# Optimization experiments

Measured on AMD Instinct MI355X. Metric: run time of the kernel, lower is better.

Reference implementation:

```python
import jax, jax.numpy as jnp
from jax import lax

D_MODEL = 1024
BATCH = 16
SEQ = 256
DEPTH = 4
DEC_BATCH = 8
DEC_SEQ = 4096
PAST_LEN = 512

GRID_W = 64
N_MIXERS = 3
N_LAYERS_A = (DEPTH + 2) // 3
N_LAYERS_B = (DEPTH + 1) // 3
N_LAYERS_C = DEPTH // 3
D_FF = 4 * D_MODEL
N_MOD = 6
RMS_EPS = 1e-6
ROPE_BASE = 10000.0
NEG_INF = -1e30

ATT_HEADS = 16
ATT_KV_HEADS = 4
ATT_HEAD_DIM = 64
ATT_GROUPS = ATT_HEADS // ATT_KV_HEADS
ATT_QKV_W = (ATT_HEADS + 2 * ATT_KV_HEADS) * ATT_HEAD_DIM
WINDOW = 128
BLOCK = 128

RET_HEADS = 4
RET_DK = 256
RET_DV = 512
RET_CHUNK = 128
RET_IN_W = 2 * RET_HEADS * RET_DK + 2 * RET_HEADS * RET_DV

D_RNN = 1024
LRU_BLOCKS = 8
LRU_BW = D_RNN // LRU_BLOCKS
CONV_W = 4
LRU_C = 8.0


def rms_norm(x, g):
    xf = x.astype(jnp.float32)
    y = xf * lax.rsqrt(jnp.mean(xf * xf, axis=-1, keepdims=True) + RMS_EPS)
    return (y * g.astype(jnp.float32)).astype(x.dtype)


def modulation(cvec, w_ada, b_ada):
    m = jax.nn.silu(cvec) @ w_ada + b_ada
    return jnp.split(m[:, None, :], N_MOD, axis=-1)


def modulate(x, g, shift, scale):
    return rms_norm(x, g) * (1.0 + scale) + shift


def grid_positions(T):
    rows = T // GRID_W
    row = jnp.repeat(jnp.arange(rows, dtype=jnp.int32), GRID_W)
    col = jnp.tile(jnp.arange(GRID_W, dtype=jnp.int32), rows)
    return row, col


def rope_1d(x, pos):
    half = x.shape[-1] // 2
    inv = ROPE_BASE ** (-jnp.arange(half, dtype=jnp.float32) / half)
    ang = pos.astype(jnp.float32)[:, None] * inv[None, :]
    cos = jnp.cos(ang)[:, None, :]
    sin = jnp.sin(ang)[:, None, :]
    xf = x.astype(jnp.float32)
    x1, x2 = xf[..., :half], xf[..., half:]
    return jnp.concatenate([x1 * cos - x2 * sin, x2 * cos + x1 * sin], axis=-1).astype(x.dtype)


def axial_rope(x):
    row, col = grid_positions(x.shape[1])
    h = x.shape[-1] // 2
    return jnp.concatenate([rope_1d(x[..., :h], row), rope_1d(x[..., h:], col)], axis=-1)


def attn_project(h, w_in, q_gain, k_gain):
    B, T, _ = h.shape
    qkv = h @ w_in
    q_end = ATT_HEADS * ATT_HEAD_DIM
    k_end = q_end + ATT_KV_HEADS * ATT_HEAD_DIM
    q = rms_norm(qkv[..., :q_end].reshape(B, T, ATT_HEADS, ATT_HEAD_DIM), q_gain)
    k = rms_norm(qkv[..., q_end:k_end].reshape(B, T, ATT_KV_HEADS, ATT_HEAD_DIM), k_gain)
    v = qkv[..., k_end:].reshape(B, T, ATT_KV_HEADS, ATT_HEAD_DIM)
    return q, k, v


def sink_column(sink, B, Q):
    s = sink.astype(jnp.float32).reshape(ATT_KV_HEADS, ATT_GROUPS)[None, :, :, None, None]
    return jnp.broadcast_to(s, (B, ATT_KV_HEADS, ATT_GROUPS, Q, 1))


def context_attention(q, k, v, sink):
    B, L, H, d = q.shape
    qg = q.reshape(B, L, ATT_KV_HEADS, ATT_GROUPS, d)
    s = jnp.einsum('bqhgd,bkhd->bhgqk', qg, k, preferred_element_type=jnp.float32) * (d ** -0.5)
    p = jax.nn.softmax(jnp.concatenate([s, sink_column(sink, B, L)], axis=-1), axis=-1)[..., :L]
    o = jnp.einsum('bhgqk,bkhd->bqhgd', p.astype(v.dtype), v)
    return o.reshape(B, L, H, d)


def latent_window_attention(q, k, v, k_ctx, v_ctx, sink):
    B, T, H, d = q.shape
    L = k_ctx.shape[1]
    nb = T // BLOCK
    span = BLOCK + 2 * WINDOW
    scale = d ** -0.5
    qg = q.reshape(B, T, ATT_KV_HEADS, ATT_GROUPS, d)
    pad = ((0, 0), (WINDOW, WINDOW), (0, 0), (0, 0))
    kp = jnp.pad(k, pad)
    vp = jnp.pad(v, pad)
    rel = jnp.arange(span)[None, :] - WINDOW - jnp.arange(BLOCK)[:, None]
    near = jnp.abs(rel) <= WINDOW
    sink_col = sink_column(sink, B, BLOCK)

    def one_block(n):
        start = n * BLOCK
        qb = lax.dynamic_slice_in_dim(qg, start, BLOCK, axis=1)
        kb = lax.dynamic_slice_in_dim(kp, start, span, axis=1)
        vb = lax.dynamic_slice_in_dim(vp, start, span, axis=1)
        kpos = start - WINDOW + jnp.arange(span)
        valid = near & ((kpos >= 0) & (kpos < T))[None, :]
        s_lat = jnp.einsum('bqhgd,bkhd->bhgqk', qb, kb, preferred_element_type=jnp.float32) * scale
        s_lat = jnp.where(valid, s_lat, NEG_INF)
        s_ctx = jnp.einsum('bqhgd,bkhd->bhgqk', qb, k_ctx, preferred_element_type=jnp.float32) * scale
        p = jax.nn.softmax(jnp.concatenate([s_lat, s_ctx, sink_col], axis=-1), axis=-1).astype(v.dtype)
        o = (jnp.einsum('bhgqk,bkhd->bqhgd', p[..., :span], vb)
             + jnp.einsum('bhgqk,bkhd->bqhgd', p[..., span:span + L], v_ctx))
        return o.reshape(B, BLOCK, H, d)

    out = lax.map(one_block, jnp.arange(nb))
    return jnp.moveaxis(out, 0, 1).reshape(B, T, H, d)


def retention_scan(q, k, v, log_gamma, s0, inclusive):
    B, T, H, dk = q.shape
    dv = v.shape[-1]
    C = RET_CHUNK
    nc = T // C
    qc = q.reshape(B, nc, C, H, dk)
    kc = k.reshape(B, nc, C, H, dk)
    vc = v.reshape(B, nc, C, H, dv)
    lg = log_gamma.astype(jnp.float32)
    idx = jnp.arange(C, dtype=jnp.float32)
    diff = idx[:, None] - idx[None, :]
    mask = (diff >= 0) if inclusive else (diff > 0)
    decay = jnp.where(mask[None], jnp.exp(lg[:, None, None] * jnp.maximum(diff, 0.0)[None]), 0.0)
    scores = jnp.einsum('bnihd,bnjhd->bnhij', qc, kc, preferred_element_type=jnp.float32) * decay
    o_intra = jnp.einsum('bnhij,bnjhe->bnihe', scores, vc)
    w_state = jnp.exp(lg[:, None] * (C - 1.0 - idx)[None, :])
    w_query = jnp.exp(lg[:, None] * (idx + 1.0)[None, :])
    gamma_chunk = jnp.exp(lg * C)[None, :, None, None]

    def step(s, blk):
        qn, kn, vn = blk
        o_cross = jnp.einsum('bihd,hi,bhde->bihe', qn, w_query, s)
        kv = jnp.einsum('bjhd,hj,bjhe->bhde', kn, w_state, vn)
        return gamma_chunk * s + kv, o_cross

    s_fin, o_cross = lax.scan(step, s0.astype(jnp.float32),
                              (jnp.moveaxis(qc, 1, 0), jnp.moveaxis(kc, 1, 0), jnp.moveaxis(vc, 1, 0)))
    o = o_intra + jnp.moveaxis(o_cross, 0, 1)
    return o.reshape(B, T, H, dv), s_fin


def retention_mixer(h, w_in, w_out, gn_gain, log_decay, s0_f, s0_b, rotate):
    B, T, _ = h.shape
    proj = h @ w_in
    e1 = RET_HEADS * RET_DK
    e2 = 2 * e1
    e3 = e2 + RET_HEADS * RET_DV
    q = proj[..., :e1].reshape(B, T, RET_HEADS, RET_DK)
    k = proj[..., e1:e2].reshape(B, T, RET_HEADS, RET_DK)
    v = proj[..., e2:e3].reshape(B, T, RET_HEADS, RET_DV)
    g = proj[..., e3:]
    if rotate:
        q, k = axial_rope(q), axial_rope(k)
    k = k * (RET_DK ** -0.5)
    o_f, s_f = retention_scan(q, k, v, log_decay[0], s0_f, True)
    o_b, s_b = retention_scan(jnp.flip(q, 1), jnp.flip(k, 1), jnp.flip(v, 1), log_decay[1], s0_b, False)
    o = o_f + jnp.flip(o_b, 1)
    mu = jnp.mean(o, axis=-1, keepdims=True)
    var = jnp.mean(jnp.square(o - mu), axis=-1, keepdims=True)
    o = ((o - mu) * lax.rsqrt(var + RMS_EPS)).reshape(B, T, RET_HEADS * RET_DV) * gn_gain.astype(jnp.float32)
    y = (jax.nn.silu(g) * o.astype(h.dtype)) @ w_out
    return y, s_f, s_b


def centred_depthwise_conv(x, w, b):
    left = CONV_W // 2
    right = CONV_W - 1 - left
    y = lax.conv_general_dilated(x, w[:, None, :], window_strides=(1,), padding=[(left, right)],
                                 dimension_numbers=('NWC', 'WIO', 'NWC'), feature_group_count=x.shape[-1])
    return y + b


def _linear_combine(left, right):
    a_l, u_l = left
    a_r, u_r = right
    return a_l * a_r, a_r * u_l + u_r


def rglru_scan(xc, w_r, b_r, w_i, b_i, lam, h0):
    B, T, _ = xc.shape
    xf = xc.astype(jnp.float32)
    xb = xf.reshape(B, T, LRU_BLOCKS, LRU_BW)
    r = jax.nn.sigmoid(jnp.einsum('btnc,ncd->btnd', xb, w_r.astype(jnp.float32)).reshape(B, T, D_RNN) + b_r)
    i = jax.nn.sigmoid(jnp.einsum('btnc,ncd->btnd', xb, w_i.astype(jnp.float32)).reshape(B, T, D_RNN) + b_i)
    log_a = -LRU_C * r * jax.nn.softplus(-lam.astype(jnp.float32))
    a = jnp.exp(log_a)
    u = jnp.sqrt(-jnp.expm1(2.0 * log_a)) * (i * xf)
    u = u.at[:, 0].add(a[:, 0] * h0.astype(jnp.float32))
    _, hs = lax.associative_scan(_linear_combine, (a, u), axis=1)
    return hs, hs[:, -1]


def lru_mixer(h, w_in, conv_w, conv_b, w_r, b_r, w_i, b_i, lam, w_out, h0_f, h0_b):
    proj = h @ w_in
    gate, xr = proj[..., :D_RNN], proj[..., D_RNN:]
    xc = centred_depthwise_conv(xr, conv_w, conv_b)
    h_f, s_f = rglru_scan(xc, w_r[0], b_r[0], w_i[0], b_i[0], lam[0], h0_f)
    h_b, s_b = rglru_scan(jnp.flip(xc, 1), w_r[1], b_r[1], w_i[1], b_i[1], lam[1], h0_b)
    rec = (h_f + jnp.flip(h_b, 1)).astype(h.dtype)
    y = (jax.nn.gelu(gate) * rec) @ w_out
    return y, s_f, s_b


def sq_relu_mlp(h, w_up, w_down):
    return jnp.square(jax.nn.relu(h @ w_up)) @ w_down


def setup_inputs(seed: int = 0) -> dict:
    key = jax.random.key(seed)
    ks = iter(jax.random.split(key, 48))
    D = D_MODEL

    def nrm(shape, scale):
        return jax.random.normal(next(ks), shape, jnp.float32) * scale

    ret_base = jnp.log1p(-(2.0 ** (-5.0 - jnp.arange(RET_HEADS, dtype=jnp.float32))))
    u = jax.random.uniform(next(ks), (N_LAYERS_C, 2, D_RNN), jnp.float32, 0.9, 0.999)
    return {
        'x_prompt': nrm((BATCH, SEQ, D), 1.0),
        'x_sample': nrm((DEC_BATCH, DEC_SEQ, D), 1.0),
        'cache_attn_k': nrm((DEC_BATCH, N_LAYERS_A, PAST_LEN, ATT_KV_HEADS, ATT_HEAD_DIM), 1.0),
        'cache_attn_v': nrm((DEC_BATCH, N_LAYERS_A, PAST_LEN, ATT_KV_HEADS, ATT_HEAD_DIM), 1.0),
# ... rest of the reference not shown
```

## Files before the change

kernel.hip:

```cpp
#include <hip/hip_runtime.h>
#include <hip/hip_cooperative_groups.h>
#include <cstdio>
#include <cstdint>
namespace cg = cooperative_groups;

#define LAS __attribute__((address_space(3)))
typedef unsigned short bf16_t;
typedef short bf16x8 __attribute__((ext_vector_type(8)));
typedef short s16x4 __attribute__((ext_vector_type(4)));
typedef float f32x4 __attribute__((ext_vector_type(4)));
typedef float f32x2 __attribute__((ext_vector_type(2)));
typedef float f32x16 __attribute__((ext_vector_type(16)));
typedef unsigned u32x4 __attribute__((ext_vector_type(4)));
typedef unsigned u32x2 __attribute__((ext_vector_type(2)));

#define LOG2E 1.4426950408889634f
constexpr int DM = 1024, NPROMPT = 4096, MTOK = 36864, DFF = 4096;
constexpr size_t MiB = 1u << 20;
constexpr size_t WS_MOD = 1 * MiB;
constexpr size_t WS_WUP = 2 * MiB, WS_WDN = 10 * MiB, WS_WIN = 18 * MiB, WS_WOUT = 26 * MiB, WS_WX = 30 * MiB, WS_WX2 = 32 * MiB;
constexpr size_t WS_CK = 34 * MiB, WS_CV = 38 * MiB;
constexpr size_t WS_A = 44 * MiB;
constexpr size_t WS_H = 440 * MiB;
constexpr size_t WS_AQ = 44 * MiB, WS_AK = 116 * MiB, WS_AV = 134 * MiB, WS_AO = 152 * MiB;
// ... 109 lines not shown
            const char* a3 = a2 + kstep; const char* b3 = b2 + kstep;
            PG8_LDB(B0, 0, 0); PG8_LDB(B1, 0, 1); PG8_SCHED; PG8_LDA(At, 0, 0); PG8_STAGE(PG8_SA(1, 1), a1 + hA, voffA);
            PG8_WAIT_V(8); PG8_WAIT_L(0); PG8_BAR; PG8_MMA(0, 0, At, B0); PG8_MMA(0, 1, At, B1); PG8_BAR; PG8_SCHED;
            PG8_LDA(At, 0, 1); PG8_STAGE(PG8_SB(0, 0), b2, voffB); PG8_STAGE(PG8_SB(0, 1), b2 + hB, voffB); PG8_STAGE(PG8_SA(0, 0), a2, voffA);
            PG8_WAIT_V(8); PG8_WAIT_L(0); PG8_BAR; PG8_MMA(1, 0, At, B0); PG8_MMA(1, 1, At, B1); PG8_BAR; PG8_SCHED;
            PG8_LDB(B0, 1, 0); PG8_LDB(B1, 1, 1); PG8_SCHED; PG8_LDA(At, 1, 0); PG8_STAGE(PG8_SA(0, 1), a2 + hA, voffA);
            PG8_WAIT_V(8); PG8_WAIT_L(0); PG8_BAR; PG8_MMA(0, 0, At, B0); PG8_MMA(0, 1, At, B1); PG8_BAR; PG8_SCHED;
            PG8_LDA(At, 1, 1); PG8_STAGE(PG8_SB(1, 0), b3, voffB); PG8_STAGE(PG8_SB(1, 1), b3 + hB, voffB); PG8_STAGE(PG8_SA(1, 0), a3, voffA);
            PG8_WAIT_V(8); PG8_WAIT_L(0); PG8_BAR; PG8_MMA(1, 0, At, B0); PG8_MMA(1, 1, At, B1); PG8_BAR; PG8_SCHED;
        }
        if (wr == 0) PG8_BAR;
        E(acc, cur, wr, wc, fr, fq);
        if (!has_next) break;
#pragma unroll
        for (int a = 0; a < 2; ++a)
#pragma unroll
            for (int b = 0; b < 2; ++b)
#pragma unroll
                for (int m = 0; m < 4; ++m)
#pragma unroll
                    for (int n = 0; n < 2; ++n) acc[a][b][m][n] = (f32x4){0.f, 0.f, 0.f, 0.f};
        cur = nxt; cA = nA; cB = nB; ++ui; cnt = cur.kq >= 0 ? ntq : nt;
        if (wr == 1) PG8_BAR;
    }
    PG8_WAIT_V(0);
    PG8_BAR;
#undef PG8_SA
#undef PG8_SB
#undef PG8_STAGE
#undef PG8_LDA
#undef PG8_LDB
#undef PG8_MMA
#undef PG8_WAIT_V
#undef PG8_WAIT_L
#undef PG8_BAR
#undef PG8_SCHED
}

template <int ACT> struct EpiStore {
    static constexpr bool PERM = true;
    bf16_t* O; int ldc;
    __device__ __forceinline__ void operator()(const f32x4 (&acc)[2][2][4][2], const Unit& u, int wr, int wc, int fr, int fq) const {
        fr = launder(fr); fq = launder(fq);
        const int row0 = u.pm * BM + wr * 64 + fr, col0 = u.pn * BM + wc * 32 + 8 * fq;
#pragma unroll
        for (int ai = 0; ai < 2; ++ai)
#pragma unroll
            for (int m = 0; m < 4; ++m) { bf16_t* rowp = O + (size_t)(row0 + ai * HALF + m * 16) * ldc + col0;
#pragma unroll
                for (int bj = 0; bj < 2; ++bj) { f32x4 v0 = acc[ai][bj][m][0], v1 = acc[ai][bj][m][1];
                    if (ACT == 2) {
#pragma unroll
                        for (int e = 0; e < 4; ++e) { const float a = fmaxf(v0[e], 0.f), b = fmaxf(v1[e], 0.f); v0[e] = a * a; v1[e] = b * b; } }
                    u32x4 w; w.x = cvt_pk_bf16(v0[0], v0[1]); w.y = cvt_pk_bf16(v0[2], v0[3]); w.z = cvt_pk_bf16(v1[0], v1[1]); w.w = cvt_pk_bf16(v1[2], v1[3]);
                    *(u32x4*)(rowp + bj * HALF) = w; } asm volatile("" ::: "memory"); }
    }
};
struct EpiResid {
    static constexpr bool PERM = true;
    float* x; const float* gate; float* part;
    __device__ __forceinline__ void operator()(const f32x4 (&acc)[2][2][4][2], const Unit& u, int wr, int wc, int fr, int fq) const {
        fr = launder(fr); fq = launder(fq);
        const int row0 = u.pm * BM + wr * 64 + fr, col0 = u.pn * BM + wc * 32 + 8 * fq;
        if (u.kq >= 0) {
#pragma unroll
            for (int ai = 0; ai < 2; ++ai)
#pragma unroll
                for (int m = 0; m < 4; ++m) { float* rowp = part + ((size_t)u.kq * 4096 + (row0 + ai * HALF + m * 16 - 32768)) * DM + col0;
#pragma unroll
                    for (int bj = 0; bj < 2; ++bj)
#pragma unroll
                        for (int n = 0; n < 2; ++n) *(f32x4*)(rowp + bj * HALF + 4 * n) = acc[ai][bj][m][n]; }
            return;
        }
        const float* gp = gate + (size_t)modidx(u.pm * BM) * 6144 + col0;
        f32x4 gv[2][2];
#pragma unroll
        for (int bj = 0; bj < 2; ++bj)
#pragma unroll
            for (int n = 0; n < 2; ++n) gv[bj][n] = *(const f32x4*)(gp + bj * HALF + 4 * n);
#pragma unroll
        for (int ai = 0; ai < 2; ++ai)
#pragma unroll
            for (int m = 0; m < 4; ++m) { float* rowp = x + (size_t)(row0 + ai * HALF + m * 16) * DM + col0;
#pragma unroll
                for (int bj = 0; bj < 2; ++bj)
#pragma unroll
                    for (int n = 0; n < 2; ++n) { f32x4* p = (f32x4*)(rowp + bj * HALF + 4 * n); *p = *p + gv[bj][n] * acc[ai][bj][m][n]; }
                asm volatile("" ::: "memory"); }
    }
};
__device__ __forceinline__ void st4(bf16_t* p, const f32x4 v) { u32x2 w; w.x = cvt_pk_bf16(v[0], v[1]); w.y = cvt_pk_bf16(v[2], v[3]); *(u32x2*)p = w; }
struct EpiAttnQKV {
    static constexpr bool PERM = false;
    bf16_t *q, *k, *v; float *nk, *nv; const float *qg, *kg; int slot;
    __device__ __forceinline__ void operator()(const f32x4 (&acc)[2][2][4][2], const Unit& u, int wr, int wc, int fr, int fq) const {
        fr = launder(fr); fq = launder(fq);
        const int pn = u.pn;
#pragma unroll
        for (int ai = 0; ai < 2; ++ai)
#pragma unroll
            for (int m = 0; m < 4; ++m) {
                const int r = u.pm * BM + ai * HALF + wr * 64 + m * 16 + fr;
                f32x4 v00 = acc[ai][0][m][0], v01 = acc[ai][0][m][1], v10 = acc[ai][1][m][0], v11 = acc[ai][1][m][1];
                if (pn < 5) {
                    float ss = 0.f;
#pragma unroll
                    for (int e = 0; e < 4; ++e) ss += v00[e] * v00[e] + v01[e] * v01[e] + v10[e] * v10[e] + v11[e] * v11[e];
                    ss += __shfl_xor(ss, 16); ss += __shfl_xor(ss, 32);
                    const float rs = rsqrtf(ss * (1.f / 64.f) + 1e-6f);
                    const float* gn = (pn < 4 ? qg : kg) + 4 * fq;
                    v00 = v00 * rs * *(const f32x4*)(gn); v01 = v01 * rs * *(const f32x4*)(gn + 16); v10 = v10 * rs * *(const f32x4*)(gn + 32); v11 = v11 * rs * *(const f32x4*)(gn + 48);
                    if (r >= NPROMPT) {
                        const int t = (r - NPROMPT) & 4095; const float rp = (float)(t >> 6), cp = (float)(t & 63);
#pragma unroll
                        for (int e = 0; e < 4; ++e) {
                            const float inv = __builtin_amdgcn_exp2f(-(float)(4 * fq + e) * (13.287712379549449f / 16.f)); float c, s;
                            rope_cs(rp, inv, c, s); { const float x1 = v00[e], x2 = v01[e]; v00[e] = x1 * c - x2 * s; v01[e] = x2 * c + x1 * s; }
                            rope_cs(cp, inv, c, s); { const float x1 = v10[e], x2 = v11[e]; v10[e] = x1 * c - x2 * s; v11[e] = x2 * c + x1 * s; }
                        }
                    }
                }
                if (pn < 4) {
                    bf16_t* d = q + (size_t)r * 1024 + (4 * pn + wc) * 64 + 4 * fq;
                    constexpr float QS = 0.125f * LOG2E; st4(d, v00 * QS); st4(d + 16, v01 * QS); st4(d + 32, v10 * QS); st4(d + 48, v11 * QS);
                } else {
                    bf16_t* d = (pn == 4 ? k : v) + (size_t)r * 256 + wc * 64 + 4 * fq;
                    st4(d, v00); st4(d + 16, v01); st4(d + 32, v10); st4(d + 48, v11);
                    if (r < NPROMPT) { const int b = r >> 8, t = r & 255; float* o = (pn == 4 ? nk : nv) + ((size_t)(b * 2 + slot) * 256 + t) * 256 + wc * 64 + 4 * fq;
                        *(f32x4*)o = v00; *(f32x4*)(o + 16) = v01; *(f32x4*)(o + 32) = v10; *(f32x4*)(o + 48) = v11; }
                }
            }
    }
};
struct EpiRetQKV {
    static constexpr bool PERM = false;
    bf16_t *q, *k, *v;
    __device__ __forceinline__ void operator()(const f32x4 (&acc)[2][2][4][2], const Unit& u, int wr, int wc, int fr, int fq) const {
        fr = launder(fr); fq = launder(fq);
        const int pn = u.pn;
#pragma unroll
        for (int ai = 0; ai < 2; ++ai)
#pragma unroll
            for (int m = 0; m < 4; ++m) {
                const int r = u.pm * BM + ai * HALF + wr * 64 + m * 16 + fr;
                f32x4 v00 = acc[ai][0][m][0], v01 = acc[ai][0][m][1], v10 = acc[ai][1][m][0], v11 = acc[ai][1][m][1];
                if (pn < 8) {
                    if (r >= NPROMPT) {
                        const int t = (r - NPROMPT) & 4095; const float rp = (float)(t >> 6), cp = (float)(t & 63);
#pragma unroll
                        for (int e = 0; e < 4; ++e) {
                            const float inv = __builtin_amdgcn_exp2f(-(float)(16 * wc + 4 * fq + e) * (13.287712379549449f / 64.f)); float c, s;
                            rope_cs(rp, inv, c, s); { const float x1 = v00[e], x2 = v01[e]; v00[e] = x1 * c - x2 * s; v01[e] = x2 * c + x1 * s; }
                            rope_cs(cp, inv, c, s); { const float x1 = v10[e], x2 = v11[e]; v10[e] = x1 * c - x2 * s; v11[e] = x2 * c + x1 * s; }
                        }
                    }
                    if (pn >= 4) { v00 = v00 * 0.0625f; v01 = v01 * 0.0625f; v10 = v10 * 0.0625f; v11 = v11 * 0.0625f; }
                }
                bf16_t* d = (pn < 4 ? q + (size_t)r * 1024 + pn * 256 : pn < 8 ? k + (size_t)r * 1024 + (pn - 4) * 256 : v + (size_t)r * 2048 + (pn - 8) * 256) + 16 * wc + 4 * fq;
                st4(d, v00); st4(d + 64, v01); st4(d + 128, v10); st4(d + 192, v11);
            }
    }
};
template <int MODE> struct EpiLateGate {
    static constexpr bool PERM = true;
    bf16_t* Z; int ldz; const float* fin; const float* gn;
    __device__ __forceinline__ void operator()(const f32x4 (&acc)[2][2][4][2], const Unit& u, int wr, int wc, int fr, int fq) const {
        fr = launder(fr); fq = launder(fq);
        const int row0 = u.pm * BM + wr * 64 + fr, col0 = u.pn * BM + wc * 32 + 8 * fq;
#pragma unroll
        for (int ai = 0; ai < 2; ++ai)
// ... 77 lines not shown
    const int lane = lane_id_v(); (void)lane_; asm volatile("" : "+s"(gw));
    const int nblk = N / 32, nitems = (K / 64) * nblk;
    for (int item = gw; item < nitems; item += NGW) {
        const int kb = item / nblk, nb = item % nblk, k0 = 64 * kb, n0 = 32 * nb;
        const float* cp = wcol<MODE>(s0, s1, n0 + (lane & 31));
#pragma unroll 8
        for (int i = 0; i < 32; ++i) { const int kk = 2 * i + (lane >> 5); scr[kk * 33 + (lane & 31)] = cp[(size_t)(k0 + kk) * ld]; }
        asm volatile("s_waitcnt lgkmcnt(0)" ::: "memory");
        const int c = lane & 7;
#pragma unroll
        for (int j = 0; j < 4; ++j) { const int n = (lane >> 3) + 8 * j; const LAS float* s = scr + (8 * c) * 33 + n;
            u32x4 o; o.x = cvt_pk_bf16(s[0 * 33], s[1 * 33]); o.y = cvt_pk_bf16(s[2 * 33], s[3 * 33]); o.z = cvt_pk_bf16(s[4 * 33], s[5 * 33]); o.w = cvt_pk_bf16(s[6 * 33], s[7 * 33]);
            *(u32x4*)(WT + (size_t)(n0 + n) * K + k0 + 8 * c) = o; }
        asm volatile("s_waitcnt lgkmcnt(0)" ::: "memory");
    }
}
template <class AT>
__device__ __forceinline__ void convert_layer_weights(const AT& a, unsigned char* ws, int layer, LAS unsigned char* lds, int wave, int lane, int gw, int NGW) {
    LAS float* scr = (LAS float*)(lds + wave * 8448);
    wconv<0>(inp(a, 12) + (size_t)layer * DM * DFF, nullptr, DFF, DM, DFF, (bf16_t*)(ws + WS_WUP), scr, lane, gw, NGW);
    wconv<0>(inp(a, 13) + (size_t)layer * DFF * DM, nullptr, DM, DFF, DM, (bf16_t*)(ws + WS_WDN), scr, lane, gw, NGW);
    const int kind = layer % 3, slot = layer / 3;
    if (kind == 0) {
        wconv<1>(inp(a, 14) + (size_t)slot * DM * 1536, nullptr, 1536, DM, 1536, (bf16_t*)(ws + WS_WIN), scr, lane, gw, NGW);
        wconv<0>(inp(a, 15) + (size_t)slot * DM * DM, nullptr, DM, DM, DM, (bf16_t*)(ws + WS_WOUT), scr, lane, gw, NGW);
    } else if (kind == 1) {
        wconv<2>(inp(a, 19) + (size_t)slot * DM * 6144, nullptr, 6144, DM, 4096, (bf16_t*)(ws + WS_WIN), scr, lane, gw, NGW);
        wconv<0>(inp(a, 19) + (size_t)slot * DM * 6144 + 4096, nullptr, 6144, DM, 2048, (bf16_t*)(ws + WS_WX), scr, lane, gw, NGW);
        wconv<0>(inp(a, 20) + (size_t)slot * 2048 * DM, nullptr, DM, 2048, DM, (bf16_t*)(ws + WS_WOUT), scr, lane, gw, NGW);
    } else {
        wconv<0>(inp(a, 23) + (size_t)slot * DM * 2048 + 1024, nullptr, 2048, DM, 1024, (bf16_t*)(ws + WS_WIN), scr, lane, gw, NGW);
        wconv<0>(inp(a, 23) + (size_t)slot * DM * 2048, nullptr, 2048, DM, 1024, (bf16_t*)(ws + WS_WX), scr, lane, gw, NGW);
        wconv<3>(inp(a, 26) + (size_t)slot * 2 * 8 * 16384, inp(a, 28) + (size_t)slot * 2 * 8 * 16384, 128, 128, 4096, (bf16_t*)(ws + WS_WX2), scr, lane, gw, NGW);
        wconv<0>(inp(a, 31) + (size_t)slot * DM * DM, nullptr, DM, DM, DM, (bf16_t*)(ws + WS_WOUT), scr, lane, gw, NGW);
    }
}

__device__ __forceinline__ void mod_phase(const KArgs& a, LAS unsigned char* lds, const int wv) {
    LAS float* sc = (LAS float*)lds;
    LAS float* red = (LAS float*)(lds + 36864);
    const int tid = (wv * 64 + lane_id_v());
    if (bid_s() >= 384) return;
    for (int i = tid; i < 9 * 1024; i += 512) { const int j = i >> 10, k = i & 1023; const float v = j == 0 ? inp(a, 7)[k] : inp(a, 6)[(j - 1) * 1024 + k]; sc[i] = fsilu(v); }
    __syncthreads();
    float* modt = (float*)(a.ws + WS_MOD);
    const int cl = tid & 63, ks = tid >> 6;
    for (int item = bid_s(); item < 384; item += gridDim.x) {
        const int l = item / 96, cg_ = item % 96, col = cg_ * 64 + cl;
        const float* w = inp(a, 10) + (size_t)l * DM * 6144 + col;
        float acc[9];
#pragma unroll
        for (int j = 0; j < 9; ++j) acc[j] = 0.f;
        for (int k0 = ks * 128; k0 < ks * 128 + 128; k0 += 16) {
            float wv[16];
#pragma unroll
            for (int u = 0; u < 16; ++u) wv[u] = w[(size_t)(k0 + u) * 6144];
#pragma unroll
            for (int u = 0; u < 16; ++u)
#pragma unroll
                for (int j = 0; j < 9; ++j) acc[j] += sc[j * 1024 + k0 + u] * wv[u];
        }
#pragma unroll
        for (int j = 0; j < 9; ++j) red[(ks * 9 + j) * 64 + cl] = acc[j];
        __syncthreads();
        for (int idx = tid; idx < 576; idx += 512) { const int j = idx >> 6, c2 = idx & 63; float s = inp(a, 11)[(size_t)l * 6144 + cg_ * 64 + c2];
#pragma unroll
            for (int q = 0; q < 8; ++q) s += red[(q * 9 + j) * 64 + c2];
            modt[((size_t)l * 9 + j) * 6144 + cg_ * 64 + c2] = s; }
        __syncthreads();
    }
}
__device__ __forceinline__ void cache_phase(const KArgs& a, const int wv) {
    const size_t n4 = (size_t)8 * 2 * 512 * 256 / 4;
    for (size_t i = (size_t)bid_s() * 512 + (wv * 64 + lane_id_v()); i < 2 * n4; i += (size_t)gridDim.x * 512) {
        const bool isv = i >= n4; const size_t j = isv ? i - n4 : i;
        const f32x4 v = *(const f32x4*)((isv ? inp(a, 3) : inp(a, 2)) + j * 4);
        st4((bf16_t*)(a.ws + (isv ? WS_CV : WS_CK)) + j * 4, v);
    }
}
template <bool FIRST>
__device__ __forceinline__ void norm_phase(const float* xp_, const float* xs_, float* xres, const float* gain, const float* modl, int sh_chunk, bf16_t* hout, int lane_, int gw, int NGW, const float* part = nullptr, const float* fixgate = nullptr) {
    const int lane = lane_id_v(); (void)lane_; asm volatile("" : "+s"(gw));
    for (int r = gw; r < MTOK; r += NGW) {
        const float* xr = FIRST ? (r < NPROMPT ? xp_ + (size_t)r * DM : xs_ + (size_t)(r - NPROMPT) * DM) : xres + (size_t)r * DM;
        f32x4 v[4]; float s = 0.f;
#pragma unroll
        for (int j = 0; j < 4; ++j) { v[j] = *(const f32x4*)(xr + 4 * lane + 256 * j); s += v[j][0] * v[j][0] + v[j][1] * v[j][1] + v[j][2] * v[j][2] + v[j][3] * v[j][3]; }
        if (FIRST) {
#pragma unroll
            for (int j = 0; j < 4; ++j) *(f32x4*)(xres + (size_t)r * DM + 4 * lane + 256 * j) = v[j];
        }
        if (!FIRST && part != nullptr && r >= 32768) {
            const float* gp = fixgate + (size_t)modidx(r) * 6144; s = 0.f;
#pragma unroll
            for (int j = 0; j < 4; ++j) { const int c = 4 * lane + 256 * j; const float* pp = part + (size_t)(r - 32768) * DM + c;
                const f32x4 ps = ((*(const f32x4*)pp + *(const f32x4*)(pp + (size_t)4096 * DM)) + *(const f32x4*)(pp + (size_t)2 * 4096 * DM)) + *(const f32x4*)(pp + (size_t)3 * 4096 * DM);
                v[j] = v[j] + *(const f32x4*)(gp + c) * ps; *(f32x4*)(xres + (size_t)r * DM + c) = v[j];
                s += v[j][0] * v[j][0] + v[j][1] * v[j][1] + v[j][2] * v[j][2] + v[j][3] * v[j][3]; }
        }
        const float rs = rsqrtf(wave_sum(s) * (1.f / DM) + 1e-6f);
        const float* mp = modl + (size_t)modidx(r) * 6144 + sh_chunk * 1024;
#pragma unroll
        for (int j = 0; j < 4; ++j) { const int c = 4 * lane + 256 * j; const f32x4 g = *(const f32x4*)(gain + c), sh = *(const f32x4*)(mp + c), sc = *(const f32x4*)(mp + 1024 + c);
            const f32x4 y = v[j] * rs * g * (1.f + sc) + sh; st4(hout + (size_t)r * DM + c, y); }
    }
}

__device__ __forceinline__ bf16x8 tr8(const LAS bf16_t* p0, const LAS bf16_t* p1) {
    const s16x4 a = __builtin_amdgcn_ds_read_tr16_b64_v4i16((LAS s16x4*)p0);
    const s16x4 b = __builtin_amdgcn_ds_read_tr16_b64_v4i16((LAS s16x4*)p1);
    return (bf16x8){a[0], a[1], a[2], a[3], b[0], b[1], b[2], b[3]};
}
__device__ __forceinline__ f32x16 mfma32(bf16x8 a, bf16x8 b, f32x16 c) { return __builtin_amdgcn_mfma_f32_32x32x16_bf16(a, b, c, 0, 0, 0); }
__device__ __forceinline__ f32x4 mfma16(bf16x8 a, bf16x8 b, f32x4 c) { return __builtin_amdgcn_mfma_f32_16x16x32_bf16(a, b, c, 0, 0, 0); }
__device__ __forceinline__ float fexp2(float x) { return __builtin_amdgcn_exp2f(x); }

__device__ __forceinline__ void att_tile(const LAS bf16_t* Ks, const LAS bf16_t* Vs, const bf16x8 (&Qf)[2][4], f32x16 (&ot)[2][2], float (&mrun)[2], float (&lrun)[2],
                                         bool skipw, bool needmask, int kpos0, int qpos0, int l31, int lh, int q4, int p4, int blk) {
            if (!skipw) {
                f32x16 sc[2][2];
#pragma unroll
                for (int cb = 0; cb < 2; ++cb)
#pragma unroll
                    for (int kk = 0; kk < 2; ++kk)
#pragma unroll
                        for (int r = 0; r < 16; ++r) sc[cb][kk][r] = 0.f;
#pragma unroll
                for (int s = 0; s < 4; ++s) {
                    const bf16x8 k0 = *(const LAS bf16x8*)(Ks + l31 * 72 + 16 * s + 8 * lh), k1 = *(const LAS bf16x8*)(Ks + (32 + l31) * 72 + 16 * s + 8 * lh);
                    sc[0][0] = mfma32(k0, Qf[0][s], sc[0][0]); sc[0][1] = mfma32(k1, Qf[0][s], sc[0][1]);
                    sc[1][0] = mfma32(k0, Qf[1][s], sc[1][0]); sc[1][1] = mfma32(k1, Qf[1][s], sc[1][1]);
                }
                bf16x8 pf[2][2][2];
#pragma unroll
                for (int cb = 0; cb < 2; ++cb) {
                    const int qpos = qpos0 + cb * 32 + l31;
                    float mx = -3.0e38f;
                    if (needmask) {
#pragma unroll
                        for (int r = 0; r < 16; ++r) { const int d0 = kpos0 + (r & 3) + 8 * (r >> 2) + 4 * lh - qpos, d1 = d0 + 32;
                            if (d0 > 128 || d0 < -128) sc[cb][0][r] = -1e30f; if (d1 > 128 || d1 < -128) sc[cb][1][r] = -1e30f; }
                    }
#pragma unroll
                    for (int r = 0; r < 16; ++r) mx = fmaxf(mx, fmaxf(sc[cb][0][r], sc[cb][1][r]));
                    mx = fmaxf(mx, __shfl_xor(mx, 32));
                    const float mnew = fmaxf(mrun[cb], mx), alpha = fexp2(mrun[cb] - mnew); mrun[cb] = mnew;
                    float ls = 0.f;
#pragma unroll
                    for (int r = 0; r < 16; ++r) { sc[cb][0][r] = fexp2(sc[cb][0][r] - mnew); sc[cb][1][r] = fexp2(sc[cb][1][r] - mnew); ls += sc[cb][0][r] + sc[cb][1][r]; }
                    lrun[cb] = lrun[cb] * alpha + ls;
                    if (__builtin_amdgcn_ballot_w64(alpha != 1.f) != 0ull) { ot[0][cb] = ot[0][cb] * alpha; ot[1][cb] = ot[1][cb] * alpha; }
#pragma unroll
                    for (int kk = 0; kk < 2; ++kk)
#pragma unroll
                        for (int s2 = 0; s2 < 2; ++s2) {
                            u32x4 w0;
                            w0.x = cvt_pk_bf16(sc[cb][kk][8 * s2 + 0], sc[cb][kk][8 * s2 + 1]); w0.y = cvt_pk_bf16(sc[cb][kk][8 * s2 + 2], sc[cb][kk][8 * s2 + 3]);
                            w0.z = cvt_pk_bf16(sc[cb][kk][8 * s2 + 4], sc[cb][kk][8 * s2 + 5]); w0.w = cvt_pk_bf16(sc[cb][kk][8 * s2 + 6], sc[cb][kk][8 * s2 + 7]);
                            pf[cb][kk][s2] = __builtin_bit_cast(bf16x8, w0);
                        }
                }
#pragma unroll
                for (int db = 0; db < 2; ++db)
#pragma unroll
                    for (int kbk = 0; kbk < 2; ++kbk)
#pragma unroll
                        for (int s2 = 0; s2 < 2; ++s2) {
                            const LAS bf16_t* vp = Vs + (kbk * 32 + 16 * s2 + 4 * lh + q4) * 72 + 32 * db + 16 * blk + 4 * p4;
                            const bf16x8 vf = tr8(vp, vp + 8 * 72);
                            ot[db][0] = mfma32(vf, pf[0][kbk][s2], ot[db][0]);
                            ot[db][1] = mfma32(vf, pf[1][kbk][s2], ot[db][1]);
                        }
            }
}
__device__ __forceinline__ void attn_phase(LAS unsigned char* lds, const bf16_t* qb, const bf16_t* kb, const bf16_t* vb, const bf16_t* ck, const bf16_t* cv, bf16_t* ob, const float* sink, const int wv) {
    LAS bf16_t* Ks = (LAS bf16_t*)lds; LAS bf16_t* Vs = (LAS bf16_t*)(lds + 9216);
    const int wid = wv, lane = lane_id_v(), tid = wid * 64 + lane, g = wid >> 1, qh = wid & 1;
    const int l31 = lane & 31, lh = lane >> 5, q4 = (lane & 15) >> 2, p4 = lane & 3, blk = (lane >> 4) & 1;
    const int skey = tid >> 3, sdc = tid & 7;
    for (int it = bid_s(); it < 1152; it += gridDim.x) {
// ... 335 lines not shown
    const int wave = wave_id_s(), lane = 0, G = gridDim.x, gw = bid_s() * 8 + wave, NGW = G * 8;
#define ws karg_ptr(264)
#define XR ((float*)karg_ptr(256))
#define modt ((float*)(ws + WS_MOD))
#define hbuf ((bf16_t*)(ws + WS_H))
#define WUP ((bf16_t*)(ws + WS_WUP))
#define WDN ((bf16_t*)(ws + WS_WDN))
#define WIN ((bf16_t*)(ws + WS_WIN))
#define WOUT ((bf16_t*)(ws + WS_WOUT))
#define WX ((bf16_t*)(ws + WS_WX))
#define WX2 ((bf16_t*)(ws + WS_WX2))
    mod_phase(a, lds, wave); __syncthreads();
    cache_phase(a, wave);
    convert_layer_weights(a, ws, 0, lds, wave, lane, gw, NGW);
    if (bid_s() == 0 && wave == 0) { const int l_ = lane_id_v(); if (l_ < 32) ((const float**)ws)[l_] = a.in[l_]; }
    for (int rb_ = opq(REP_BAR); rb_ > 0; --rb_) gbar((unsigned*)(ws + WS_BAR), bst, wave);
    if (wave == 0 && lane_id_v() == 0) {
        unsigned* bar_ = (unsigned*)(ws + WS_BAR); bool ok_ = gridDim.x == 256;
        for (unsigned j = 0; j < 16; ++j) { const unsigned c_ = xb_ld(&bar_[XB_XCNT(j)]); ok_ = ok_ && (c_ == (j < 8 ? 32u : 0u)); }
        const unsigned v_ = bst[3]; if (ok_) bst[2] = (v_ & 255u) * 8u + (v_ >> 8);
    }
    __syncthreads();
#define tb (KTab{(const float* const*)ws})
    constexpr int KS = 1;
    for (int layer = 0; layer < 4; ++layer) {
        const int kind = layer % 3, slot = layer / 3;
#define modl (modt + (size_t)layer * 9 * 6144)
        pg8::StaticOrder S;
        if (layer == 0) norm_phase<true>(inp(tb, 0), inp(tb, 1), XR, inp(tb, 8), modl, 0, hbuf, lane, gw, NGW);
        else { norm_phase<false>(nullptr, nullptr, XR, inp(tb, 8) + layer * DM, modl, 0, hbuf, lane, gw, NGW, KS ? (const float*)(ws + WS_PART_M) : nullptr, modl - 9 * 6144 + 5 * 1024); __syncthreads(); convert_layer_weights(tb, ws, layer, lds, wave, lane, gw, NGW); }
        for (int rb_ = opq(REP_BAR); rb_ > 0; --rb_) gbar((unsigned*)(ws + WS_BAR), bst, wave);
        if (kind == 0) {
            bf16_t *q = (bf16_t*)(ws + WS_AQ), *k = (bf16_t*)(ws + WS_AK), *v = (bf16_t*)(ws + WS_AV), *o = (bf16_t*)(ws + WS_AO);
            { pg8::Gemm g{hbuf, WIN, MTOK, 1536, 1024, 1024, 1024, 31, 0}; S.init(MTOK, 1536, G, bid_s());
              pg8::EpiAttnQKV E{q, k, v, XR + OUT_K, XR + OUT_V, inp(tb, 16) + slot * 64, inp(tb, 17) + slot * 64, slot};
              pg8::gemm_phase(lds, g, S, E, wave); }
            for (int rb_ = opq(REP_BAR); rb_ > 0; --rb_) gbar((unsigned*)(ws + WS_BAR), bst, wave);
            for (int rp_ = opq(REP_ATT); rp_ > 0; --rp_) attn_phase(lds, q, k, v, (const bf16_t*)(ws + WS_CK) + (size_t)slot * 512 * 256, (const bf16_t*)(ws + WS_CV) + (size_t)slot * 512 * 256, o, inp(tb, 18) + slot * 16, wave);
            for (int rb_ = opq(REP_BAR); rb_ > 0; --rb_) gbar((unsigned*)(ws + WS_BAR), bst, wave);
            { pg8::Gemm g{o, WOUT, MTOK, 1024, 1024, 1024, 1024, 31, 0}; S.init(MTOK, 1024, G, bid_s(), KS); pg8::EpiResid E{XR, modl + 2 * 1024, (float*)(ws + WS_PART_A)}; pg8::gemm_phase(lds, g, S, E, wave); }
            for (int rb_ = opq(REP_BAR); rb_ > 0; --rb_) gbar((unsigned*)(ws + WS_BAR), bst, wave);
        } else if (kind == 1) {
            bf16_t *q = (bf16_t*)(ws + WS_RQ), *k = (bf16_t*)(ws + WS_RK), *v = (bf16_t*)(ws + WS_RV), *o = (bf16_t*)(ws + WS_RO);
            float* statp = (float*)(ws + WS_RSTP); float* fin = (float*)(ws + WS_RFIN);
            { pg8::Gemm g{hbuf, WIN, MTOK, 4096, 1024, 1024, 1024, 31, 0}; S.init(MTOK, 4096, G, bid_s()); pg8::EpiRetQKV E{q, k, v}; pg8::gemm_phase(lds, g, S, E, wave); }
            for (int rb_ = opq(REP_BAR); rb_ > 0; --rb_) gbar((unsigned*)(ws + WS_BAR), bst, wave);
            for (int rp_ = opq(REP_RET); rp_ > 0; --rp_) ret_scan_phase(lds, q, k, v, o, statp, inp(tb, 22) + slot * 8, inp(tb, 4), XR + OUT_RET, wave);
            for (int rb_ = opq(REP_BAR); rb_ > 0; --rb_) gbar((unsigned*)(ws + WS_BAR), bst, wave);
            bf16_t* h2 = (bf16_t*)(ws + WS_RQ);
            norm_phase<false>(nullptr, nullptr, XR, inp(tb, 8) + layer * DM, modl, 0, h2, lane, gw, NGW);
            ret_fin_phase(statp, fin, wave);
            for (int rb_ = opq(REP_BAR); rb_ > 0; --rb_) gbar((unsigned*)(ws + WS_BAR), bst, wave);
            { pg8::Gemm g{h2, WX, MTOK, 2048, 1024, 1024, 1024, 31, 0}; S.init(MTOK, 2048, G, bid_s()); pg8::EpiLateGate<0> E{o, 2048, fin, inp(tb, 21) + slot * 2048}; pg8::gemm_phase(lds, g, S, E, wave); }
            for (int rb_ = opq(REP_BAR); rb_ > 0; --rb_) gbar((unsigned*)(ws + WS_BAR), bst, wave);
            { pg8::Gemm g{o, WOUT, MTOK, 1024, 2048, 2048, 2048, 31, 0}; S.init(MTOK, 1024, G, bid_s(), KS); pg8::EpiResid E{XR, modl + 2 * 1024, (float*)(ws + WS_PART_R)}; pg8::gemm_phase(lds, g, S, E, wave); }
            for (int rb_ = opq(REP_BAR); rb_ > 0; --rb_) gbar((unsigned*)(ws + WS_BAR), bst, wave);
        } else {
            bf16_t *xr = (bf16_t*)(ws + WS_LXR), *xc = (bf16_t*)(ws + WS_LXC), *la = (bf16_t*)(ws + WS_LLA), *uu = (bf16_t*)(ws + WS_LU), *rec = (bf16_t*)(ws + WS_LREC);
            float* agg = (float*)(ws + WS_LAGG);
            { pg8::Gemm g{hbuf, WIN, MTOK, 1024, 1024, 1024, 1024, 31, 0}; S.init(MTOK, 1024, G, bid_s()); pg8::EpiStore<0> E{xr, 1024}; pg8::gemm_phase(lds, g, S, E, wave); }
            for (int rb_ = opq(REP_BAR); rb_ > 0; --rb_) gbar((unsigned*)(ws + WS_BAR), bst, wave);
            for (int rp_ = opq(REP_LRU); rp_ > 0; --rp_) lru_conv_phase(xr, xc, inp(tb, 24) + slot * 4096, inp(tb, 25) + slot * 1024, wave);
            for (int rb_ = opq(REP_BAR); rb_ > 0; --rb_) gbar((unsigned*)(ws + WS_BAR), bst, wave);
            { pg8::Gemm g{xc, WX2, MTOK, 4096, 128, 1024, 128, 1, 256}; S.init(MTOK, 4096, G, bid_s());
              pg8::EpiLruGates E{xc, la, uu, inp(tb, 27) + slot * 2048, inp(tb, 29) + slot * 2048, inp(tb, 30) + slot * 2048}; pg8::gemm_phase(lds, g, S, E, wave); }
            for (int rb_ = opq(REP_BAR); rb_ > 0; --rb_) gbar((unsigned*)(ws + WS_BAR), bst, wave);
            for (int rp_ = opq(REP_LRU); rp_ > 0; --rp_) lru_scanA_phase(la, uu, agg, wave);
            for (int rb_ = opq(REP_BAR); rb_ > 0; --rb_) gbar((unsigned*)(ws + WS_BAR), bst, wave);
            for (int rp_ = opq(REP_LRU); rp_ > 0; --rp_) lru_scanC_phase(la, uu, agg, rec, inp(tb, 5) + slot * 2048, XR + OUT_LRU, wave);
            for (int rb_ = opq(REP_BAR); rb_ > 0; --rb_) gbar((unsigned*)(ws + WS_BAR), bst, wave);
            { pg8::Gemm g{hbuf, WX, MTOK, 1024, 1024, 1024, 1024, 31, 0}; S.init(MTOK, 1024, G, bid_s()); pg8::EpiLateGate<1> E{rec, 1024, nullptr, nullptr}; pg8::gemm_phase(lds, g, S, E, wave); }
            for (int rb_ = opq(REP_BAR); rb_ > 0; --rb_) gbar((unsigned*)(ws + WS_BAR), bst, wave);
            { pg8::Gemm g{rec, WOUT, MTOK, 1024, 1024, 1024, 1024, 31, 0}; S.init(MTOK, 1024, G, bid_s(), KS); pg8::EpiResid E{XR, modl + 2 * 1024, (float*)(ws + WS_PART_L)}; pg8::gemm_phase(lds, g, S, E, wave); }
            for (int rb_ = opq(REP_BAR); rb_ > 0; --rb_) gbar((unsigned*)(ws + WS_BAR), bst, wave);
        }
        norm_phase<false>(nullptr, nullptr, XR, inp(tb, 9) + layer * DM, modl, 3, hbuf, lane, gw, NGW, KS ? (const float*)(ws + (kind == 0 ? WS_PART_A : kind == 1 ? WS_PART_R : WS_PART_L)) : nullptr, modl + 2 * 1024);
        for (int rb_ = opq(REP_BAR); rb_ > 0; --rb_) gbar((unsigned*)(ws + WS_BAR), bst, wave);
        bf16_t* hid = (bf16_t*)(ws + WS_HID);
        for (int rp_ = opq(REP_UP); rp_ > 0; --rp_) { pg8::Gemm g{hbuf, WUP, MTOK, 4096, 1024, 1024, 1024, 31, 0}; S.init(MTOK, 4096, G, bid_s()); pg8::EpiStore<2> E{hid, 4096}; pg8::gemm_phase(lds, g, S, E, wave); }
        for (int rb_ = opq(REP_BAR); rb_ > 0; --rb_) gbar((unsigned*)(ws + WS_BAR), bst, wave);
        { pg8::Gemm g{hid, WDN, MTOK, 1024, 4096, 4096, 4096, 31, 0}; S.init(MTOK, 1024, G, bid_s(), KS); pg8::EpiResid E{XR, modl + 5 * 1024, (float*)(ws + WS_PART_M)}; pg8::gemm_phase(lds, g, S, E, wave); }
        for (int rb_ = opq(REP_BAR); rb_ > 0; --rb_) gbar((unsigned*)(ws + WS_BAR), bst, wave);
    }
    if (KS) {
        const int layer = 3; const float* gate = modl + 5 * 1024; const float* part = (const float*)(ws + WS_PART_M); float* xo = XR;
        const int l_ = lane_id_v();
        for (int r = 32768 + gw; r < MTOK; r += NGW) { const float* gp = gate + (size_t)modidx(r) * 6144;
#pragma unroll
            for (int j = 0; j < 4; ++j) { const int c = 4 * l_ + 256 * j; const float* pp = part + (size_t)(r - 32768) * DM + c;
                const f32x4 ps = ((*(const f32x4*)pp + *(const f32x4*)(pp + (size_t)4096 * DM)) + *(const f32x4*)(pp + (size_t)2 * 4096 * DM)) + *(const f32x4*)(pp + (size_t)3 * 4096 * DM);
                f32x4* xp = (f32x4*)(xo + (size_t)r * DM + c); *xp = *xp + *(const f32x4*)(gp + c) * ps; } }
    }
}

#undef ws
#undef XR
#undef modt
#undef hbuf
#undef WUP
#undef WDN
#undef WIN
#undef WOUT
#undef WX
#undef WX2
#undef modl
#undef tb
extern "C" void kernel_launch(void* const* d_in, const int* in_sizes, int n_in, void* d_out, int out_size, void* d_ws, size_t ws_size, hipStream_t stream) {
    static int grid = 0;
    if (grid == 0) {
        int dev = 0, cus = 0, per_cu = 0;
        hipGetDevice(&dev); hipDeviceGetAttribute(&cus, hipDeviceAttributeMultiprocessorCount, dev);
        if (hipFuncSetAttribute((const void*)fwd_mega, hipFuncAttributeMaxDynamicSharedMemorySize, LDS_BYTES) != hipSuccess) { fprintf(stderr, "hipFuncSetAttribute failed\n"); grid = -1; return; }
        if (hipOccupancyMaxActiveBlocksPerMultiprocessor(&per_cu, (const void*)fwd_mega, 512, LDS_BYTES) != hipSuccess || per_cu < 1) { fprintf(stderr, "occupancy query: %d\n", per_cu); per_cu = 1; }
        (void)hipGetLastError();
        grid = cus * per_cu;
        if (grid != 256) { fprintf(stderr, "kernel_launch: this build needs exactly 256 resident workgroups (got %d)\n", grid); grid = -1; return; }
        if (n_in != 32 || ws_size < 512 * MiB) { fprintf(stderr, "kernel_launch: unexpected n_in %d / ws %zu\n", n_in, ws_size); grid = -1; return; }
    }
    if (grid < 0) return;
    KArgs a{};
    for (int i = 0; i < 32; ++i) a.in[i] = (const float*)d_in[i];
    a.out = (float*)d_out; a.ws = (unsigned char*)d_ws;
    if (hipMemsetAsync((char*)d_ws + WS_BAR, 0, 16384, stream) != hipSuccess) { fprintf(stderr, "memset failed\n"); return; }
    void* args[] = {&a};
    hipError_t e = hipLaunchCooperativeKernel((const void*)fwd_mega, dim3(grid), dim3(512), args, LDS_BYTES, stream);
    if (e != hipSuccess) fprintf(stderr, "cooperative launch failed: %s (grid %d)\n", hipGetErrorString(e), grid);
}
```

Baseline: 6.371 ms.

## Store residual stream in bf16 and expand to fp32 in a final pass

The fp32 residual buffer is now held as bf16 inside the same row-strided workspace. This covers the GEMM residual epilogue, the norm phase and the split-K fixup. A closing pass then widens each row back to fp32 in place, with a waitcnt so the bf16 reads finish before the wider writes land. The aim is to halve the memory traffic of every residual read-modify-write and norm read across layers. In exchange it adds a final full pass and accumulates the residual in reduced precision, which risks accuracy drift.

```diff
diff --git a/kernel.hip b/kernel.hip
--- a/kernel.hip
+++ b/kernel.hip
@@ -215,11 +215,11 @@
 #pragma unroll
         for (int ai = 0; ai < 2; ++ai)
 #pragma unroll
-            for (int m = 0; m < 4; ++m) { float* rowp = x + (size_t)(row0 + ai * HALF + m * 16) * DM + col0;
-#pragma unroll
-                for (int bj = 0; bj < 2; ++bj)
-#pragma unroll
-                    for (int n = 0; n < 2; ++n) { f32x4* p = (f32x4*)(rowp + bj * HALF + 4 * n); *p = *p + gv[bj][n] * acc[ai][bj][m][n]; }
+            for (int m = 0; m < 4; ++m) { bf16_t* rowp = (bf16_t*)x + (size_t)(row0 + ai * HALF + m * 16) * 2048 + col0;
+#pragma unroll
+                for (int bj = 0; bj < 2; ++bj) { u32x4* p = (u32x4*)(rowp + bj * HALF); const u32x4 w = *p;
+                    const f32x4 xa = (f32x4){bflo(w.x), bfhi(w.x), bflo(w.y), bfhi(w.y)} + gv[bj][0] * acc[ai][bj][m][0], xb = (f32x4){bflo(w.z), bfhi(w.z), bflo(w.w), bfhi(w.w)} + gv[bj][1] * acc[ai][bj][m][1];
+                    u32x4 o; o.x = cvt_pk_bf16(xa[0], xa[1]); o.y = cvt_pk_bf16(xa[2], xa[3]); o.z = cvt_pk_bf16(xb[0], xb[1]); o.w = cvt_pk_bf16(xb[2], xb[3]); *p = o; }
                 asm volatile("" ::: "memory"); }
     }
 };
@@ -463,20 +463,24 @@
 __device__ __forceinline__ void norm_phase(const float* xp_, const float* xs_, float* xres, const float* gain, const float* modl, int sh_chunk, bf16_t* hout, int lane_, int gw, int NGW, const float* part = nullptr, const float* fixgate = nullptr) {
     const int lane = lane_id_v(); (void)lane_; asm volatile("" : "+s"(gw));
     for (int r = gw; r < MTOK; r += NGW) {
-        const float* xr = FIRST ? (r < NPROMPT ? xp_ + (size_t)r * DM : xs_ + (size_t)(r - NPROMPT) * DM) : xres + (size_t)r * DM;
+        const float* xr = FIRST ? (r < NPROMPT ? xp_ + (size_t)r * DM : xs_ + (size_t)(r - NPROMPT) * DM) : nullptr;
+        bf16_t* xb = (bf16_t*)xres + (size_t)r * 2048;
         f32x4 v[4]; float s = 0.f;
 #pragma unroll
-        for (int j = 0; j < 4; ++j) { v[j] = *(const f32x4*)(xr + 4 * lane + 256 * j); s += v[j][0] * v[j][0] + v[j][1] * v[j][1] + v[j][2] * v[j][2] + v[j][3] * v[j][3]; }
+        for (int j = 0; j < 4; ++j) {
+            if (FIRST) v[j] = *(const f32x4*)(xr + 4 * lane + 256 * j);
+            else { const u32x2 w = *(const u32x2*)(xb + 4 * lane + 256 * j); v[j] = (f32x4){bflo(w.x), bfhi(w.x), bflo(w.y), bfhi(w.y)}; }
+            s += v[j][0] * v[j][0] + v[j][1] * v[j][1] + v[j][2] * v[j][2] + v[j][3] * v[j][3]; }
         if (FIRST) {
 #pragma unroll
-            for (int j = 0; j < 4; ++j) *(f32x4*)(xres + (size_t)r * DM + 4 * lane + 256 * j) = v[j];
+            for (int j = 0; j < 4; ++j) st4(xb + 4 * lane + 256 * j, v[j]);
         }
         if (!FIRST && part != nullptr && r >= 32768) {
             const float* gp = fixgate + (size_t)modidx(r) * 6144; s = 0.f;
 #pragma unroll
             for (int j = 0; j < 4; ++j) { const int c = 4 * lane + 256 * j; const float* pp = part + (size_t)(r - 32768) * DM + c;
                 const f32x4 ps = ((*(const f32x4*)pp + *(const f32x4*)(pp + (size_t)4096 * DM)) + *(const f32x4*)(pp + (size_t)2 * 4096 * DM)) + *(const f32x4*)(pp + (size_t)3 * 4096 * DM);
-                v[j] = v[j] + *(const f32x4*)(gp + c) * ps; *(f32x4*)(xres + (size_t)r * DM + c) = v[j];
+                v[j] = v[j] + *(const f32x4*)(gp + c) * ps; st4(xb + c, v[j]);
                 s += v[j][0] * v[j][0] + v[j][1] * v[j][1] + v[j][2] * v[j][2] + v[j][3] * v[j][3]; }
         }
         const float rs = rsqrtf(wave_sum(s) * (1.f / DM) + 1e-6f);
@@ -978,14 +982,21 @@
         { pg8::Gemm g{hid, WDN, MTOK, 1024, 4096, 4096, 4096, 31, 0}; S.init(MTOK, 1024, G, bid_s(), KS); pg8::EpiResid E{XR, modl + 5 * 1024, (float*)(ws + WS_PART_M)}; pg8::gemm_phase(lds, g, S, E, wave); }
         for (int rb_ = opq(REP_BAR); rb_ > 0; --rb_) gbar((unsigned*)(ws + WS_BAR), bst, wave);
     }
-    if (KS) {
+    {
         const int layer = 3; const float* gate = modl + 5 * 1024; const float* part = (const float*)(ws + WS_PART_M); float* xo = XR;
         const int l_ = lane_id_v();
-        for (int r = 32768 + gw; r < MTOK; r += NGW) { const float* gp = gate + (size_t)modidx(r) * 6144;
-#pragma unroll
-            for (int j = 0; j < 4; ++j) { const int c = 4 * l_ + 256 * j; const float* pp = part + (size_t)(r - 32768) * DM + c;
-                const f32x4 ps = ((*(const f32x4*)pp + *(const f32x4*)(pp + (size_t)4096 * DM)) + *(const f32x4*)(pp + (size_t)2 * 4096 * DM)) + *(const f32x4*)(pp + (size_t)3 * 4096 * DM);
-                f32x4* xp = (f32x4*)(xo + (size_t)r * DM + c); *xp = *xp + *(const f32x4*)(gp + c) * ps; } }
+        for (int r = gw; r < MTOK; r += NGW) { const bf16_t* xb = (const bf16_t*)xo + (size_t)r * 2048; f32x4 v[4];
+#pragma unroll
+            for (int j = 0; j < 4; ++j) { const u32x2 w = *(const u32x2*)(xb + 4 * l_ + 256 * j); v[j] = (f32x4){bflo(w.x), bfhi(w.x), bflo(w.y), bfhi(w.y)}; }
+            if (KS && r >= 32768) { const float* gp = gate + (size_t)modidx(r) * 6144;
+#pragma unroll
+                for (int j = 0; j < 4; ++j) { const int c = 4 * l_ + 256 * j; const float* pp = part + (size_t)(r - 32768) * DM + c;
+                    const f32x4 ps = ((*(const f32x4*)pp + *(const f32x4*)(pp + (size_t)4096 * DM)) + *(const f32x4*)(pp + (size_t)2 * 4096 * DM)) + *(const f32x4*)(pp + (size_t)3 * 4096 * DM);
+                    v[j] = v[j] + *(const f32x4*)(gp + c) * ps; } }
+            asm volatile("s_waitcnt vmcnt(0)" ::: "memory");
+#pragma unroll
+            for (int j = 0; j < 4; ++j) *(f32x4*)(xo + (size_t)r * DM + 4 * l_ + 256 * j) = v[j];
+        }
     }
 }
 
```

Result: faster. 6.184 ms (-2.9%).
